# Kernel tuning notes

Measured on AMD Instinct MI355X. Metric: run time of the kernel, lower is better.

Reference implementation:

```python
import math
import jax, jax.numpy as jnp
from jax import lax
import numpy as np

D_MODEL = 1024
BATCH = 16
SEQ = 256
DEPTH = 2
DEC_BATCH = 2
DEC_SEQ = 4096
PAST_LEN = 256

GRID_W = 64
Q_BLOCK = 128
HEAD_DIM = 64
ROPE_THETA = 10000.0
A_HEADS = 4
A_KV_HEADS = 2
A_GROUP = A_HEADS // A_KV_HEADS
A_WIDTH = A_HEADS * HEAD_DIM
B_HEADS = 4
B_QK_DIM = 64
B_V_DIM = 2 * B_QK_DIM
B_WIDTH = B_HEADS * B_V_DIM
C_GROUPS = 4
C_GROUP_DIM = 64
C_WIDTH = C_GROUPS * C_GROUP_DIM
MIX_WIDTH = A_WIDTH + B_WIDTH + C_WIDTH
IN_SIZES = [A_HEADS * HEAD_DIM, A_KV_HEADS * HEAD_DIM, A_KV_HEADS * HEAD_DIM,
            B_HEADS * 2 * B_QK_DIM, B_HEADS * 2 * B_QK_DIM, B_HEADS * B_V_DIM, C_WIDTH]
IN_WIDTH = sum(IN_SIZES)
IN_SPLITS = [int(s) for s in np.cumsum(IN_SIZES)[:-1]]
FFN_DIM = 2816
N_MOD = 9
ALPHA = (2.0 * DEPTH) ** 0.25
BETA = (8.0 * DEPTH) ** -0.25
LN_EPS = 1e-5
RMS_EPS = 1e-6


def layer_norm(x, g, b):
    xf = x.astype(jnp.float32)
    mu = jnp.mean(xf, -1, keepdims=True)
    xc = xf - mu
    var = jnp.mean(xc * xc, -1, keepdims=True)
    return (xc * lax.rsqrt(var + LN_EPS) * g + b).astype(x.dtype)


def rms_norm(x, g):
    xf = x.astype(jnp.float32)
    y = xf * lax.rsqrt(jnp.mean(xf * xf, -1, keepdims=True) + RMS_EPS)
    return (y * g).astype(x.dtype)


def rope_tables(length):
    rows = length // GRID_W
    row = jnp.repeat(jnp.arange(rows), GRID_W).astype(jnp.float32)
    col = jnp.tile(jnp.arange(GRID_W), rows).astype(jnp.float32)
    half = HEAD_DIM // 2
    inv = 1.0 / (ROPE_THETA ** (jnp.arange(0, half, 2, dtype=jnp.float32) / half))
    ar = row[:, None] * inv
    ac = col[:, None] * inv
    cos = jnp.concatenate([jnp.cos(ar), jnp.cos(ar), jnp.cos(ac), jnp.cos(ac)], -1)
    sin = jnp.concatenate([jnp.sin(ar), jnp.sin(ar), jnp.sin(ac), jnp.sin(ac)], -1)
    return cos, sin


def _rot_half(y):
    q = y.shape[-1] // 2
    return jnp.concatenate([-y[..., q:], y[..., :q]], -1)


def apply_rope(x, cos, sin):
    half = HEAD_DIM // 2
    rot = jnp.concatenate([_rot_half(x[..., :half]), _rot_half(x[..., half:])], -1)
    out = x.astype(jnp.float32) * cos[:, None, :] + rot.astype(jnp.float32) * sin[:, None, :]
    return out.astype(x.dtype)


def sweep_queries(fn, q):
    b, length = q.shape[0], q.shape[1]
    nb = length // Q_BLOCK
    qb = jnp.moveaxis(q.reshape((b, nb, Q_BLOCK) + q.shape[2:]), 1, 0)
    out = jnp.moveaxis(lax.map(fn, qb), 0, 1)
    return out.reshape((b, length) + out.shape[3:])


def gqa_attention(q, k, v):
    scale = HEAD_DIM ** -0.5
    def blk(qb):
        s = jnp.einsum('bqhgd,bkhd->bhgqk', qb, k).astype(jnp.float32) * scale
        p = jax.nn.softmax(s, axis=-1)
        return jnp.einsum('bhgqk,bkhd->bqhgd', p.astype(v.dtype), v)
    return sweep_queries(blk, q)


def diff_attention(q, k, v, lam):
    scale = B_QK_DIM ** -0.5
    def blk(qb):
        s = jnp.einsum('bqhcd,bkhcd->bhcqk', qb, k).astype(jnp.float32) * scale
        p = jax.nn.softmax(s, axis=-1)
        w = p[:, :, 0] - lam * p[:, :, 1]
        return jnp.einsum('bhqk,bkhe->bqhe', w.astype(v.dtype), v)
    return sweep_queries(blk, q)


def fourier_mix(u):
    b, length, _ = u.shape
    ug = u.reshape(b, length, C_GROUPS, C_GROUP_DIM).astype(jnp.float32)
    f = jnp.fft.fft2(ug, axes=(1, 3), norm='ortho').real
    return f.reshape(b, length, C_WIDTH).astype(u.dtype)


def token_mix(h, w_in, g_qa, g_ka, lam, lam_init, g_subln, w_fourier, w_out, ctx):
    b, length, _ = h.shape
    proj = h @ w_in
    qa, ka, va, qb, kb, vb, uc = jnp.split(proj, IN_SPLITS, axis=-1)
    qa = rms_norm(qa.reshape(b, length, A_HEADS, HEAD_DIM), g_qa)
    ka = rms_norm(ka.reshape(b, length, A_KV_HEADS, HEAD_DIM), g_ka)
    va = va.reshape(b, length, A_KV_HEADS, HEAD_DIM)
    qb = qb.reshape(b, length, B_HEADS * 2, B_QK_DIM)
    kb = kb.reshape(b, length, B_HEADS * 2, B_QK_DIM)
    vb = vb.reshape(b, length, B_HEADS, B_V_DIM)
    if ctx is None:
        new = (ka, va, kb.reshape(b, length, B_HEADS, 2 * B_QK_DIM), vb)
        ka_all, va_all = ka, va
        kb_all = kb.reshape(b, length, B_HEADS, 2, B_QK_DIM)
        vb_all = vb
    else:
        cos, sin = rope_tables(length)
        qa = apply_rope(qa, cos, sin)
        ka = apply_rope(ka, cos, sin)
        qb = apply_rope(qb, cos, sin)
        kb = apply_rope(kb, cos, sin)
        c_ka, c_va, c_kb, c_vb = ctx
        lc = c_ka.shape[1]
        ka_all = jnp.concatenate([c_ka, ka], 1)
        va_all = jnp.concatenate([c_va, va], 1)
        kb_all = jnp.concatenate([c_kb.reshape(b, lc, B_HEADS, 2, B_QK_DIM),
                                  kb.reshape(b, length, B_HEADS, 2, B_QK_DIM)], 1)
        vb_all = jnp.concatenate([c_vb, vb], 1)
        new = None
    o_a = gqa_attention(qa.reshape(b, length, A_KV_HEADS, A_GROUP, HEAD_DIM), ka_all, va_all)
    o_a = o_a.reshape(b, length, A_WIDTH)
    o_b = diff_attention(qb.reshape(b, length, B_HEADS, 2, B_QK_DIM), kb_all, vb_all, lam)
    o_b = (rms_norm(o_b, g_subln) * (1.0 - lam_init)).reshape(b, length, B_WIDTH)
    o_c = fourier_mix(uc) @ w_fourier
    out = jnp.concatenate([o_a, o_b, o_c], -1) @ w_out
    return out, new


def swiglu(h, w_gu, w_down):
    g, u = jnp.split(h @ w_gu, 2, axis=-1)
    return (jax.nn.silu(g) * u) @ w_down


def trunk(x, cvec, caches, w_mod, b_mod, w_in, g_qa, g_ka, lam_q1, lam_k1, lam_q2, lam_k2,
          g_subln, w_fourier, w_out, w_ffn1_gu, w_ffn1_down, w_ffn2_gu, w_ffn2_down, ln_g, ln_b):
    new_list = []
    for l in range(DEPTH):
        mod = jax.nn.silu(cvec) @ w_mod[l] + b_mod[l]
        sh1, sc1, gt1, sh2, sc2, gt2, sh3, sc3, gt3 = [m[:, None, :] for m in jnp.split(mod, N_MOD, -1)]
        lam_init = 0.8 - 0.6 * math.exp(-0.3 * l)
        lam = (jnp.exp(jnp.sum(lam_q1[l].astype(jnp.float32) * lam_k1[l].astype(jnp.float32)))
               - jnp.exp(jnp.sum(lam_q2[l].astype(jnp.float32) * lam_k2[l].astype(jnp.float32)))
               + lam_init)
        f1 = swiglu(x * (1 + sc1) + sh1, w_ffn1_gu[l], w_ffn1_down[l])
        x = layer_norm(ALPHA * x + 0.5 * gt1 * f1, ln_g[l, 0], ln_b[l, 0])
        ctx = None if caches is None else tuple(cch[:, l] for cch in caches)
        mo, new = token_mix(x * (1 + sc2) + sh2, w_in[l], g_qa[l], g_ka[l], lam, lam_init,
                            g_subln[l], w_fourier[l], w_out[l], ctx)
        x = layer_norm(ALPHA * x + gt2 * mo, ln_g[l, 1], ln_b[l, 1])
        f2 = swiglu(x * (1 + sc3) + sh3, w_ffn2_gu[l], w_ffn2_down[l])
        x = layer_norm(ALPHA * x + 0.5 * gt3 * f2, ln_g[l, 2], ln_b[l, 2])
        if new is not None:
            new_list.append(new)
    return x, new_list


def setup_inputs(seed: int = 0) -> dict:
    key = jax.random.key(seed)
    ks = jax.random.split(key, 32)
    f32 = jnp.float32
    nrm = lambda k, s: jax.random.normal(k, s, f32)
    d = D_MODEL
    return {
        "x_prompt": nrm(ks[0], (BATCH, SEQ, d)),
        "x_sample": nrm(ks[1], (DEC_BATCH, DEC_SEQ, d)),
        "cache_a_k": nrm(ks[2], (DEC_BATCH, DEPTH, PAST_LEN, A_KV_HEADS, HEAD_DIM)),
        "cache_a_v": nrm(ks[3], (DEC_BATCH, DEPTH, PAST_LEN, A_KV_HEADS, HEAD_DIM)),
        "cache_b_k": nrm(ks[4], (DEC_BATCH, DEPTH, PAST_LEN, B_HEADS, 2 * B_QK_DIM)),
        "cache_b_v": nrm(ks[5], (DEC_BATCH, DEPTH, PAST_LEN, B_HEADS, B_V_DIM)),
        "c": nrm(ks[6], (DEC_BATCH, d)),
        "c_ctx": nrm(ks[7], (d,)),
        "w_mod": nrm(ks[8], (DEPTH, d, N_MOD * d)) * (0.5 * d ** -0.5),
        "b_mod": nrm(ks[9], (DEPTH, N_MOD * d)) * 0.01,
        "w_in": nrm(ks[10], (DEPTH, d, IN_WIDTH)) * d ** -0.5,
        "g_qa": 1.0 + 0.02 * nrm(ks[11], (DEPTH, HEAD_DIM)),
        "g_ka": 1.0 + 0.02 * nrm(ks[12], (DEPTH, HEAD_DIM)),
        "lam_q1": 0.1 * nrm(ks[13], (DEPTH, B_QK_DIM)),
        "lam_k1": 0.1 * nrm(ks[14], (DEPTH, B_QK_DIM)),
        "lam_q2": 0.1 * nrm(ks[15], (DEPTH, B_QK_DIM)),
        "lam_k2": 0.1 * nrm(ks[16], (DEPTH, B_QK_DIM)),
        "g_subln": 1.0 + 0.02 * nrm(ks[17], (DEPTH, B_V_DIM)),
        "w_fourier": nrm(ks[18], (DEPTH, C_WIDTH, C_WIDTH)) * C_WIDTH ** -0.5,
        "w_out": nrm(ks[19], (DEPTH, MIX_WIDTH, d)) * (BETA * MIX_WIDTH ** -0.5),
        "w_ffn1_gu": nrm(ks[20], (DEPTH, d, 2 * FFN_DIM)) * d ** -0.5,
        "w_ffn1_down": nrm(ks[21], (DEPTH, FFN_DIM, d)) * (BETA * FFN_DIM ** -0.5),
        "w_ffn2_gu": nrm(ks[22], (DEPTH, d, 2 * FFN_DIM)) * d ** -0.5,
        "w_ffn2_down": nrm(ks[23], (DEPTH, FFN_DIM, d)) * (BETA * FFN_DIM ** -0.5),
        "ln_g": 1.0 + 0.02 * nrm(ks[24], (DEPTH, 3, d)),
        "ln_b": 0.02 * nrm(ks[25], (DEPTH, 3, d)),
    }


def reference(x_prompt, x_sample, cache_a_k, cache_a_v, cache_b_k, cache_b_v, c, c_ctx,
              w_mod, b_mod, w_in, g_qa, g_ka, lam_q1, lam_k1, lam_q2, lam_k2, g_subln,
              w_fourier, w_out, w_ffn1_gu, w_ffn1_down, w_ffn2_gu, w_ffn2_down, ln_g, ln_b):
    weights = (w_mod, b_mod, w_in, g_qa, g_ka, lam_q1, lam_k1, lam_q2, lam_k2, g_subln,
               w_fourier, w_out, w_ffn1_gu, w_ffn1_down, w_ffn2_gu, w_ffn2_down, ln_g, ln_b)
    y_prompt, new = trunk(x_prompt, c_ctx[None, :], None, *weights)
    new_a_k = jnp.stack([n[0] for n in new], axis=1)
    new_a_v = jnp.stack([n[1] for n in new], axis=1)
    new_b_k = jnp.stack([n[2] for n in new], axis=1)
    new_b_v = jnp.stack([n[3] for n in new], axis=1)
    y_sample, _ = trunk(x_sample, c, (cache_a_k, cache_a_v, cache_b_k, cache_b_v), *weights)
    return (y_prompt, y_sample, new_a_k, new_a_v, new_b_k, new_b_v)
```

## Files before the change

kernel.hip:

```cpp
#include <hip/hip_runtime.h>
#include <hip/hip_cooperative_groups.h>
#include <cstdio>
#include <cstdint>
namespace cg = cooperative_groups;

#ifndef MK_PER_PHASE
#define MK_PER_PHASE 0
#endif

#define DI __device__ __forceinline__
#define LAS __attribute__((address_space(3)))
typedef unsigned short bf16_t;
typedef short bf16x8 __attribute__((ext_vector_type(8)));
typedef short s16x4 __attribute__((ext_vector_type(4)));
typedef float f32x4 __attribute__((ext_vector_type(4)));
typedef float f32x16 __attribute__((ext_vector_type(16)));
typedef unsigned u32x4 __attribute__((ext_vector_type(4)));
typedef unsigned u32x2 __attribute__((ext_vector_type(2)));
typedef __bf16 bf16x2_t __attribute__((ext_vector_type(2)));
typedef float f32x2_t __attribute__((ext_vector_type(2)));

DI unsigned pk2(float lo, float hi) { f32x2_t v = {lo, hi}; bf16x2_t b = __builtin_convertvector(v, bf16x2_t); return __builtin_bit_cast(unsigned, b); }
DI bf16_t f2bf(float f) { return (bf16_t)(pk2(f, 0.f) & 0xffffu); }
DI int otid() { int t = threadIdx.x; asm volatile("" : "+v"(t)); return t; }
DI float wave_sum(float v) { v += __shfl_xor(v, 1); v += __shfl_xor(v, 2); v += __shfl_xor(v, 4); v += __shfl_xor(v, 8); v += __shfl_xor(v, 16); v += __shfl_xor(v, 32); return v; }

constexpr int T = 12288, TP = 4096, D = 1024, FF = 2816, NIN = 2560, LKS = 4352;
constexpr float ALPHA = 1.41421356237f;
constexpr float QSCALE = 0.125f * 1.44269504089f;

constexpr size_t al256(size_t x) { return (x + 255) & ~(size_t)255; }
constexpr size_t WS_CTL = 0;
constexpr size_t WS_MOD = 16384;
constexpr size_t WS_ROPE = WS_MOD + al256(2 * 3 * 9216 * 4);
constexpr size_t WS_DFTP = WS_ROPE + 8192;
constexpr size_t WS_DFTS = WS_DFTP + 256 * 512 * 2;
constexpr size_t WS_WGU1 = WS_DFTS + (size_t)4096 * 8192 * 2;
constexpr size_t WS_WD1 = WS_WGU1 + (size_t)5632 * 1024 * 2;
constexpr size_t WS_WIN = WS_WD1 + (size_t)1024 * 2816 * 2;
constexpr size_t WS_WOUT = WS_WIN + (size_t)2560 * 1024 * 2;
constexpr size_t WS_WGU2 = WS_WOUT + (size_t)1024 * 1024 * 2;
constexpr size_t WS_WD2 = WS_WGU2 + (size_t)5632 * 1024 * 2;
constexpr size_t WS_X = WS_WD2 + (size_t)1024 * 2816 * 2;
// ... 39 lines not shown
        int wgid = (int)L; { const int q = nwg / NXCD, r = nwg % NXCD, xcd = wgid % NXCD, off = wgid / NXCD; wgid = (xcd < r ? xcd * (q + 1) : r * (q + 1) + (xcd - r) * q) + off; }
        const int nig = WGM * nN, gid = wgid / nig, fm = gid * WGM, gsz = (nM - fm) < WGM ? (nM - fm) : WGM;
        u.pm = fm + ((wgid % nig) % gsz); u.pn = (wgid % nig) / gsz; u.ko = 0; return true;
    }
};
struct FourOrder {
    int G, c, total, mode;
    DI bool next(int i, Unit& u) const {
        const int L = i * G + c - (mode ? 32 : 0); if (L < 0 || L >= total) return false;
        u.ko = 0;
        if (mode == 0) { u.pm = L >> 1; u.pn = L & 1; } else { u.pm = 0; u.pn = L; }
        return true;
    }
};

template <class Epi, class Sched, bool ALIGN_EPI, bool SP2>
DI void gemm_phase(LAS unsigned char* lds, const Gemm g, const Sched& S, const Epi& E) {
    int tid = threadIdx.x; asm volatile("" : "+v"(tid));
    const int wid = __builtin_amdgcn_readfirstlane(tid >> 6), lane = tid & 63, wr = wid >> 2, wc = wid & 3, fr = lane & 15, fq = lane >> 4;
    const int K = g.K, nt = K / BK, ld = g.ld;
    unsigned voffA[2], voffB[2];
#pragma unroll
    for (int i = 0; i < 2; ++i) { int R, C; stage_rc(tid * 16 + i * 8192, R, C); const int Rb = (R & ~31) + perm32(R & 31);
        voffA[i] = (unsigned)(R * ld + C) * 2u; voffB[i] = (unsigned)(Rb * ld + C) * 2u; }
    const size_t kstep = (size_t)(BK * 2);
    const size_t hstep = (size_t)HALF * ld * 2;
    const size_t tstep = 2 * hstep;
    const unsigned ldsw = (unsigned)wid * 1024u;
    const int aoff = lds_byte(wr * 64 + fr, fq * 8), boff = lds_byte(wc * 32 + fr, fq * 8);
#define PG8_SA(b, h) (((b) * 2 + (h)) * HTB)
#define PG8_SB(b, h) ((4 + (b) * 2 + (h)) * HTB)
#define PG8_STAGE(bufoff, gbase, voff) do { _Pragma("unroll") for (int _i = 0; _i < 2; ++_i) \
        __builtin_amdgcn_global_load_lds((const unsigned*)((const char*)(gbase) + (voff)[_i]), (LAS unsigned*)(lds + (bufoff) + ldsw + _i * 8192), 16, 0, 0); } while (0)
#define PG8_LDA(dst, b, h) do { _Pragma("unroll") for (int m = 0; m < 4; ++m) _Pragma("unroll") for (int k = 0; k < 2; ++k) dst[m][k] = *(const LAS bf16x8*)(lds + PG8_SA(b, h) + aoff + m * 2048 + k * 1024); } while (0)
#define PG8_LDB(dst, b, h) do { _Pragma("unroll") for (int n = 0; n < 2; ++n) _Pragma("unroll") for (int k = 0; k < 2; ++k) dst[n][k] = *(const LAS bf16x8*)(lds + PG8_SB(b, h) + boff + n * 2048 + k * 1024); } while (0)
#define PG8_MMA(ai, bj, At, Bt) do { __builtin_amdgcn_s_setprio(1); _Pragma("unroll") for (int m = 0; m < 4; ++m) _Pragma("unroll") for (int n = 0; n < 2; ++n) _Pragma("unroll") for (int k = 0; k < 2; ++k) \
        acc[ai][bj][m][n] = __builtin_amdgcn_mfma_f32_16x16x32_bf16(Bt[n][k], At[m][k], acc[ai][bj][m][n], 0, 0, 0); __builtin_amdgcn_s_setprio(0); } while (0)
#define PG8_WAIT_V(n) asm volatile("s_waitcnt vmcnt(" #n ")" ::: "memory")
#define PG8_WAIT_L(n) asm volatile("s_waitcnt lgkmcnt(" #n ")" ::: "memory")
#define PG8_BAR __builtin_amdgcn_s_barrier()
#define PG8_SCHED __builtin_amdgcn_sched_barrier(0)
    Unit cur, nxt; int ui = 0;
    if (!S.next(0, cur)) return;
    f32x4 acc[2][2][4][2];
#pragma unroll
    for (int a = 0; a < 2; ++a)
#pragma unroll
        for (int b = 0; b < 2; ++b)
#pragma unroll
            for (int m = 0; m < 4; ++m)
#pragma unroll
                for (int n = 0; n < 2; ++n) acc[a][b][m][n] = (f32x4){0.f, 0.f, 0.f, 0.f};
    bf16x8 At[4][2], B0[2][2], B1[2][2];
    const char* cA = (const char*)g.A + (size_t)cur.pm * tstep + (size_t)cur.ko * 2; const char* cB = (const char*)g.Bt + (size_t)cur.pn * tstep + (size_t)cur.ko * 2;
    if constexpr (SP2) {
        PG8_STAGE(PG8_SB(0, 0), cB, voffB); PG8_STAGE(PG8_SB(0, 1), cB + hstep, voffB); PG8_STAGE(PG8_SA(0, 0), cA, voffA); PG8_STAGE(PG8_SA(0, 1), cA + hstep, voffA);
        if (wr == 1) PG8_BAR;
        PG8_WAIT_V(2); PG8_BAR;
        PG8_STAGE(PG8_SB(1, 0), cB + kstep, voffB); PG8_STAGE(PG8_SA(1, 0), cA + kstep, voffA); PG8_STAGE(PG8_SB(1, 1), cB + hstep + kstep, voffB);
        PG8_WAIT_V(6); PG8_BAR;
    } else {
        PG8_STAGE(PG8_SB(0, 0), cB, voffB); PG8_STAGE(PG8_SA(0, 0), cA, voffA); PG8_STAGE(PG8_SB(0, 1), cB + hstep, voffB); PG8_STAGE(PG8_SA(0, 1), cA + hstep, voffA);
        if (wr == 1) PG8_BAR;
        PG8_WAIT_V(4); PG8_BAR;
        PG8_STAGE(PG8_SB(1, 0), cB + kstep, voffB); PG8_STAGE(PG8_SA(1, 0), cA + kstep, voffA); PG8_STAGE(PG8_SB(1, 1), cB + hstep + kstep, voffB);
        PG8_WAIT_V(6); PG8_BAR;
    }
    for (;;) {
        const bool has_next = S.next(ui + 1, nxt);
        const char* nA = has_next ? (const char*)g.A + (size_t)nxt.pm * tstep + (size_t)nxt.ko * 2 : cA; const char* nB = has_next ? (const char*)g.Bt + (size_t)nxt.pn * tstep + (size_t)nxt.ko * 2 : cB;
        for (int t = 0; t < nt; t += 2) {
            const bool last = (t == nt - 2);
            const char* a1 = cA + (size_t)(t + 1) * kstep;
            const char* a2 = last ? nA : cA + (size_t)(t + 2) * kstep; const char* b2 = last ? nB : cB + (size_t)(t + 2) * kstep;
            const char* a3 = a2 + kstep; const char* b3 = b2 + kstep;
            if constexpr (SP2) {
            PG8_LDB(B0, 0, 0); PG8_LDB(B1, 0, 1); PG8_SCHED; PG8_LDA(At, 0, 0); PG8_STAGE(PG8_SA(1, 1), a1 + hstep, voffA);
            PG8_WAIT_V(8); PG8_WAIT_L(0); PG8_BAR; PG8_MMA(0, 0, At, B0); PG8_MMA(0, 1, At, B1); PG8_BAR; PG8_SCHED;
            PG8_LDA(At, 0, 1); PG8_STAGE(PG8_SB(0, 0), b2, voffB); PG8_STAGE(PG8_SB(0, 1), b2 + hstep, voffB); PG8_STAGE(PG8_SA(0, 0), a2, voffA);
            PG8_WAIT_V(8); PG8_WAIT_L(0); PG8_BAR; PG8_MMA(1, 0, At, B0); PG8_MMA(1, 1, At, B1); PG8_BAR; PG8_SCHED;
            PG8_LDB(B0, 1, 0); PG8_LDB(B1, 1, 1); PG8_SCHED; PG8_LDA(At, 1, 0); PG8_STAGE(PG8_SA(0, 1), a2 + hstep, voffA);
            PG8_WAIT_V(8); PG8_WAIT_L(0); PG8_BAR; PG8_MMA(0, 0, At, B0); PG8_MMA(0, 1, At, B1); PG8_BAR; PG8_SCHED;
            PG8_LDA(At, 1, 1); PG8_STAGE(PG8_SB(1, 0), b3, voffB); PG8_STAGE(PG8_SB(1, 1), b3 + hstep, voffB); PG8_STAGE(PG8_SA(1, 0), a3, voffA);
            PG8_WAIT_V(8); PG8_WAIT_L(0); PG8_BAR; PG8_MMA(1, 0, At, B0); PG8_MMA(1, 1, At, B1); PG8_BAR; PG8_SCHED;
            } else {
// ... 35 lines not shown
#undef PG8_SA
#undef PG8_SB
#undef PG8_STAGE
#undef PG8_LDA
#undef PG8_LDB
#undef PG8_MMA
#undef PG8_WAIT_V
#undef PG8_WAIT_L
#undef PG8_BAR
#undef PG8_SCHED
}

DI int mod_of_row_tile(int pm) { return pm < 16 ? 0 : 1 + ((pm - 16) >> 4); }

struct EpiGU {
    bf16_t* ACT;
    DI void operator()(const f32x4 (&acc)[2][2][4][2], const Unit& u, int wr, int wc, int fr_in, int fq_in) const {
        int fr = fr_in, fq = fq_in; asm volatile("" : "+v"(fr), "+v"(fq));
#pragma unroll
        for (int ai = 0; ai < 2; ++ai)
#pragma unroll
            for (int m = 0; m < 4; ++m) {
                const int row = u.pm * 256 + ai * 128 + wr * 64 + m * 16 + fr;
                float o[8];
#pragma unroll
                for (int n = 0; n < 2; ++n)
#pragma unroll
                    for (int j = 0; j < 4; ++j) { const float gg = acc[ai][0][m][n][j], uu = acc[ai][1][m][n][j];
                        const float sg = gg * __builtin_amdgcn_rcpf(1.f + __builtin_amdgcn_exp2f(-1.44269504089f * gg)); o[n * 4 + j] = sg * uu; }
                u32x4 w; w.x = pk2(o[0], o[1]); w.y = pk2(o[2], o[3]); w.z = pk2(o[4], o[5]); w.w = pk2(o[6], o[7]);
                *(u32x4*)(ACT + (size_t)row * FF + u.pn * 128 + wc * 32 + fq * 8) = w;
            }
    }
};

struct EpiRes {
    const float* srcP; const float* srcS; float* X; const float* gate; float coef;
    DI void operator()(const f32x4 (&acc)[2][2][4][2], const Unit& u, int wr, int wc, int fr_in, int fq_in) const {
        int fr = fr_in, fq = fq_in; asm volatile("" : "+v"(fr), "+v"(fq));
        const float* gt = gate + mod_of_row_tile(u.pm) * 9216;
        f32x4 gv[2][2];
#pragma unroll
        for (int bj = 0; bj < 2; ++bj)
// ... 78 lines not shown
                int b, pos;
                if (prompt) { b = row >> 8; pos = row & 255; } else { const int rs = row - TP; b = rs >> 12; pos = rs & 4095; }
                float v[2][8];
#pragma unroll
                for (int bj = 0; bj < 2; ++bj)
#pragma unroll
                    for (int n = 0; n < 2; ++n)
#pragma unroll
                        for (int j = 0; j < 4; ++j) v[bj][n * 4 + j] = acc[ai][bj][m][n][j];
                if (do_norm) {
                    float ss = 0.f;
#pragma unroll
                    for (int bj = 0; bj < 2; ++bj)
#pragma unroll
                        for (int e = 0; e < 8; ++e) ss += v[bj][e] * v[bj][e];
                    ss += __shfl_xor(ss, 16); ss += __shfl_xor(ss, 32);
                    const float rs_ = rsqrtf(ss * (1.f / 64.f) + 1e-6f);
#pragma unroll
                    for (int bj = 0; bj < 2; ++bj)
#pragma unroll
                        for (int e = 0; e < 8; ++e) v[bj][e] = v[bj][e] * rs_ * gp[bj * 32 + e];
                }
                if (prompt && !is_q) {
                    float* op;
                    if (t == 1) op = out + (wc < 2 ? 12582912 : 13631488) + ((size_t)((b * 2 + l) * 256 + pos)) * 128 + (wc & 1) * 64;
                    else if (t < 6) op = out + 14680064 + ((size_t)((b * 2 + l) * 256 + pos)) * 512 + ((t - 4) * 4 + wc) * 64;
                    else op = out + 18874368 + ((size_t)((b * 2 + l) * 256 + pos)) * 512 + (t - 6) * 256 + wc * 64;
#pragma unroll
                    for (int bj = 0; bj < 2; ++bj) {
                        *(f32x4*)(op + bj * 32 + fq * 8) = (f32x4){v[bj][0], v[bj][1], v[bj][2], v[bj][3]};
                        *(f32x4*)(op + bj * 32 + fq * 8 + 4) = (f32x4){v[bj][4], v[bj][5], v[bj][6], v[bj][7]};
                    }
                }
                if (do_rope) {
#pragma unroll
                    for (int bj = 0; bj < 2; ++bj) {
                        const int pv_ = bj == 0 ? (pos >> 6) : (pos & 63);
                        const float* rp = rope + (pv_ * 16 + (fq & 1) * 8) * 2;
#pragma unroll
                        for (int e = 0; e < 8; ++e) {
                            const float cc = rp[2 * e], sn = rp[2 * e + 1];
                            const float other = __shfl_xor(v[bj][e], 32);
                            v[bj][e] = v[bj][e] * cc + (fq < 2 ? -other : other) * sn;
                        }
                    }
                }
                if (is_v) {
                    bf16_t* base; size_t pitch;
                    if (t == 1) { const int kvh = wc - 2; if (prompt) { base = VAP + (size_t)(b * 2 + kvh) * 64 * 256 + pos; pitch = 256; } else { base = VAS + (size_t)(b * 2 + kvh) * 64 * LKS + 256 + pos; pitch = LKS; } }
                    else { const int hh = (t - 6) * 2 + (wc >> 1); const int d0 = (wc & 1) * 64;
                        if (prompt) { base = VBP + ((size_t)(b * 4 + hh) * 128 + d0) * 256 + pos; pitch = 256; } else { base = VBS + ((size_t)(b * 4 + hh) * 128 + d0) * LKS + 256 + pos; pitch = LKS; } }
#pragma unroll
                    for (int bj = 0; bj < 2; ++bj)
#pragma unroll
                        for (int e = 0; e < 8; ++e) base[(size_t)(bj * 32 + fq * 8 + e) * pitch] = f2bf(v[bj][e]);
                } else {
                    bf16_t* op;
// ... 54 lines not shown
        f32x16 s0, s1;
        { const float nm = -mrun;
#pragma unroll
          for (int i = 0; i < 16; ++i) { s0[i] = nm; s1[i] = nm; } }
#pragma unroll
        for (int s = 0; s < 4; ++s) {
            const bf16x8 k0 = *(const LAS bf16x8*)(cb + r * KROW + (16 * s + 8 * h) * 2);
            const bf16x8 k1 = *(const LAS bf16x8*)(cb + (32 + r) * KROW + (16 * s + 8 * h) * 2);
            s0 = __builtin_amdgcn_mfma_f32_32x32x16_bf16(k0, qf[s], s0, 0, 0, 0);
            s1 = __builtin_amdgcn_mfma_f32_32x32x16_bf16(k1, qf[s], s1, 0, 0, 0);
        }
        float mxa[8];
#pragma unroll
        for (int i = 0; i < 8; ++i) mxa[i] = fmaxf(fmaxf(s0[2 * i], s0[2 * i + 1]), fmaxf(s1[2 * i], s1[2 * i + 1]));
        float mx = fmaxf(fmaxf(fmaxf(mxa[0], mxa[1]), fmaxf(mxa[2], mxa[3])), fmaxf(fmaxf(mxa[4], mxa[5]), fmaxf(mxa[6], mxa[7])));
        mx = fmaxf(mx, __shfl_xor(mx, 32));
        if (__builtin_amdgcn_ballot_w64(mx > 8.f) != 0ull) {
            const float dlt = fmaxf(mx, 0.f);
            const float alpha = __builtin_amdgcn_exp2f(-dlt);
            mrun += dlt; lrun *= alpha;
#pragma unroll
            for (int db = 0; db < NDB; ++db)
#pragma unroll
                for (int i = 0; i < 16; ++i) o[db][i] *= alpha;
#pragma unroll
            for (int i = 0; i < 16; ++i) { s0[i] -= dlt; s1[i] -= dlt; }
        }
        f32x2_t rs2 = {0.f, 0.f};
#pragma unroll
        for (int i = 0; i < 16; ++i) { s0[i] = __builtin_amdgcn_exp2f(s0[i]); s1[i] = __builtin_amdgcn_exp2f(s1[i]); }
#pragma unroll
// ... 10 lines not shown
#pragma unroll
                for (int db = 0; db < NDB; ++db) {
                    const LAS unsigned char* vp = cb + KBYTES + (32 * db + r) * VROW + (32 * kb + 16 * s2 + 4 * h) * 2;
                    const u32x2 lo = *(const LAS u32x2*)vp, hi = *(const LAS u32x2*)(vp + 16);
                    const u32x4 vw = {lo.x, lo.y, hi.x, hi.y};
                    o[db] = __builtin_amdgcn_mfma_f32_32x32x16_bf16(__builtin_bit_cast(bf16x8, vw), pf, o[db], 0, 0, 0);
                }
                    }
        if (more) {
            *(LAS u32x4*)(nb + kwoff) = kreg;
#pragma unroll
            for (int i = 0; i < NV; ++i) { *(LAS u32x2*)(nb + vwoff + i * 64 * VROW) = (u32x2){vreg[i].x, vreg[i].y}; *(LAS u32x2*)(nb + vwoff + i * 64 * VROW + 8) = (u32x2){vreg[i].z, vreg[i].w}; }
        }
        __syncthreads();
    }
    lrun += __shfl_xor(lrun, 32);
    const float inv = 1.f / lrun;
    bf16_t* orow = O + (size_t)(wave * 32 + r) * opitch;
#pragma unroll
    for (int db = 0; db < NDB; ++db)
#pragma unroll
        for (int g = 0; g < 4; ++g) {
            u32x2 w; w.x = pk2(o[db][4 * g] * inv, o[db][4 * g + 1] * inv); w.y = pk2(o[db][4 * g + 2] * inv, o[db][4 * g + 3] * inv);
            *(u32x2*)(orow + 32 * db + 8 * g + 4 * h) = w;
        }
}

template <int MODE> DI int srccol(int np) {
    if (MODE == 1) { const int pn = np >> 8, j = np & 255; return j < 128 ? 128 * pn + j : FF + 128 * pn + (j - 128); }
    if (MODE == 2) { const int t = np >> 8, p = np & 255; return 256 * t + 64 * ((p >> 5) & 3) + 32 * (p >> 7) + (p & 31); }
    return np;
}
DI void tr_item(const float* __restrict__ src, int Nsrc, int mode, int n0, int k0, bf16_t* __restrict__ dst, int ldd, LAS float* tile, int tid) {
    const int nn = tid & 63, kq = tid >> 6;
    int sc0, sc1;
    if (mode == 1) { sc0 = srccol<1>(n0 + nn); sc1 = srccol<1>(n0 + nn + 64); } else if (mode == 2) { sc0 = srccol<2>(n0 + nn); sc1 = srccol<2>(n0 + nn + 64); } else { sc0 = n0 + nn; sc1 = n0 + nn + 64; }
    float v0[8], v1[8];
#pragma unroll
    for (int i = 0; i < 8; ++i) { const float* rp = src + (size_t)(k0 + kq + 8 * i) * Nsrc; v0[i] = rp[sc0]; v1[i] = rp[sc1]; }
#pragma unroll
    for (int i = 0; i < 8; ++i) { tile[(kq + 8 * i) * 129 + nn] = v0[i]; tile[(kq + 8 * i) * 129 + nn + 64] = v1[i]; }
    __syncthreads();
    const int n2 = tid >> 3, kc = tid & 7;
#pragma unroll
    for (int hh = 0; hh < 2; ++hh) {
        const int nr = n2 + 64 * hh;
        u32x4 w;
        w.x = pk2(tile[(8 * kc + 0) * 129 + nr], tile[(8 * kc + 1) * 129 + nr]); w.y = pk2(tile[(8 * kc + 2) * 129 + nr], tile[(8 * kc + 3) * 129 + nr]);
        w.z = pk2(tile[(8 * kc + 4) * 129 + nr], tile[(8 * kc + 5) * 129 + nr]); w.w = pk2(tile[(8 * kc + 6) * 129 + nr], tile[(8 * kc + 7) * 129 + nr]);
        *(u32x4*)(dst + (size_t)(n0 + nr) * ldd + k0 + 8 * kc) = w;
    }
    __syncthreads();
}

DI void convert_layer(KP a, int l, LAS unsigned char* lds) {
    unsigned char* ws = a->ws; const int tid = otid(), G = gridDim.x;
    LAS float* tile = (LAS float*)(lds + 32768);
    LAS float* t64 = (LAS float*)(lds + 98304);
    __syncthreads();
    if (tid < 64) t64[tid] = cospif((float)tid * (1.f / 32.f));
    __syncthreads();
    for (int it = blockIdx.x; it < 2464; it += G) {
        const float* src; bf16_t* dst; int Nsrc, nkt, ldd, mode, j;
        if (it < 704) { j = it; src = a->in[20] + (size_t)l * D * 2 * FF; Nsrc = 2 * FF; nkt = 16; dst = (bf16_t*)(ws + WS_WGU1); ldd = D; mode = 1; }
        else if (it < 1056) { j = it - 704; src = a->in[21] + (size_t)l * FF * D; Nsrc = D; nkt = 44; dst = (bf16_t*)(ws + WS_WD1); ldd = FF; mode = 0; }
        else if (it < 1312) { j = it - 1056; src = a->in[10] + (size_t)l * D * 2304; Nsrc = 2304; nkt = 16; dst = (bf16_t*)(ws + WS_WIN); ldd = D; mode = 2; }
        else if (it < 1408) { j = it - 1312; src = a->in[19] + (size_t)l * D * D; Nsrc = D; nkt = 12; dst = (bf16_t*)(ws + WS_WOUT); ldd = D; mode = 0; }
        else if (it < 2112) { j = it - 1408; src = a->in[22] + (size_t)l * D * 2 * FF; Nsrc = 2 * FF; nkt = 16; dst = (bf16_t*)(ws + WS_WGU2); ldd = D; mode = 1; }
        else { j = it - 2112; src = a->in[23] + (size_t)l * FF * D; Nsrc = D; nkt = 44; dst = (bf16_t*)(ws + WS_WD2); ldd = FF; mode = 0; }
        tr_item(src, Nsrc, mode, (j / nkt) * 128, (j % nkt) * 64, dst, ldd, tile, tid);
    }
    { bf16_t* WinT = (bf16_t*)(ws + WS_WIN); LAS float* wt = tile;
      for (int it = blockIdx.x; it < 128; it += G) {
          const int cs = it & 1, kb = (it >> 1) & 15, g = it >> 5;
#pragma unroll
          for (int e = 0; e < 8; ++e) { const int idx = tid + 512 * e, kd = idx >> 6, cc = idx & 63; wt[kd * 65 + cc] = a->in[10][((size_t)l * D + kb * 64 + kd) * 2304 + 2048 + g * 64 + cc]; }
          __syncthreads();
          const int kd = tid & 63, kq = tid >> 6;
          float acc[8];
#pragma unroll
          for (int e = 0; e < 8; ++e) acc[e] = 0.f;
          for (int cc = 0; cc < 64; ++cc) {
              const float x = wt[kd * 65 + cc];
#pragma unroll
              for (int e = 0; e < 8; ++e) { const int idx = ((kq * 8 + e) * cc - (cs ? 16 : 0)) & 63; acc[e] += x * t64[idx]; }
// ... 90 lines not shown
      __syncthreads(); }
    convert_layer(a, 0, lds);
}

DI void p_modulate0(KP a) {
    const float* MOD = (const float*)(a->ws + WS_MOD); bf16_t* H = (bf16_t*)(a->ws + WS_H);
    for (int i = blockIdx.x * 512 + otid(); i < T * 128; i += gridDim.x * 512) {
        const int row = i >> 7, c0 = (i & 127) * 8;
        const float* sp = (row < TP) ? a->in[0] + (size_t)row * D : a->in[1] + (size_t)(row - TP) * D;
        const float* md = MOD + (size_t)(row < TP ? 0 : 1 + ((row - TP) >> 12)) * 9216;
        float v[8];
#pragma unroll
        for (int q = 0; q < 2; ++q) { const f32x4 x = *(const f32x4*)(sp + c0 + 4 * q), sh = *(const f32x4*)(md + c0 + 4 * q), sc = *(const f32x4*)(md + 1024 + c0 + 4 * q);
#pragma unroll
            for (int e = 0; e < 4; ++e) v[4 * q + e] = x[e] * (1.f + sc[e]) + sh[e]; }
        u32x4 w; w.x = pk2(v[0], v[1]); w.y = pk2(v[2], v[3]); w.z = pk2(v[4], v[5]); w.w = pk2(v[6], v[7]);
        *(u32x4*)(H + (size_t)row * D + c0) = w;
    }
}

DI void p_layernorm(const float* X, float* xo, bf16_t* H, const float* g, const float* bta, const float* modn  ) {
    const int tid = otid(), wave = tid >> 6, lane = tid & 63;
    for (int row = blockIdx.x * 8 + wave; row < T; row += gridDim.x * 8) {
        f32x4 v[4];
#pragma unroll
        for (int i = 0; i < 4; ++i) v[i] = *(const f32x4*)(X + (size_t)row * D + i * 256 + lane * 4);
        float s = 0.f;
#pragma unroll
        for (int i = 0; i < 4; ++i) s += (v[i][0] + v[i][1]) + (v[i][2] + v[i][3]);
        const float mean = wave_sum(s) * (1.f / 1024.f);
        float q = 0.f;
#pragma unroll
        for (int i = 0; i < 4; ++i) { v[i] = v[i] - mean; q += (v[i][0] * v[i][0] + v[i][1] * v[i][1]) + (v[i][2] * v[i][2] + v[i][3] * v[i][3]); }
        const float rstd = rsqrtf(wave_sum(q) * (1.f / 1024.f) + 1e-5f);
        const float* md = modn ? modn + (size_t)(row < TP ? 0 : 1 + ((row - TP) >> 12)) * 9216 : nullptr;
#pragma unroll
        for (int i = 0; i < 4; ++i) {
            const int c = i * 256 + lane * 4;
            const f32x4 y = v[i] * rstd * *(const f32x4*)(g + c) + *(const f32x4*)(bta + c);
            *(f32x4*)(xo + (size_t)row * D + c) = y;
            if (md) { const f32x4 sh = *(const f32x4*)(md + c), sc = *(const f32x4*)(md + 1024 + c);
                u32x2 w; w.x = pk2(y[0] * (1.f + sc[0]) + sh[0], y[1] * (1.f + sc[1]) + sh[1]); w.y = pk2(y[2] * (1.f + sc[2]) + sh[2], y[3] * (1.f + sc[3]) + sh[3]);
                *(u32x2*)(H + (size_t)row * D + c) = w; }
        }
    }
}

DI void p_combine(KP a, int l) {
    const int tid = otid(), wave = tid >> 6, lane = tid & 63;
    const bf16_t* OBT = (const bf16_t*)(a->ws + WS_H); bf16_t* MIX = (bf16_t*)(a->ws + WS_MIX);
    const float lam_init = (l == 0) ? 0.2f : (0.8f - 0.6f * 0.74081822068f);
    const float d1 = wave_sum(a->in[13][l * 64 + lane] * a->in[14][l * 64 + lane]), d2 = wave_sum(a->in[15][l * 64 + lane] * a->in[16][l * 64 + lane]);
    const float lam = expf(d1) - expf(d2) + lam_init;
    const float g0 = a->in[17][l * 128 + 2 * lane] * (1.f - lam_init), g1 = a->in[17][l * 128 + 2 * lane + 1] * (1.f - lam_init);
    for (int row = blockIdx.x * 8 + wave; row < T; row += gridDim.x * 8) {
#pragma unroll
        for (int hb = 0; hb < 4; ++hb) {
            const unsigned w1 = *(const unsigned*)(OBT + (size_t)row * D + hb * 256 + 2 * lane), w2 = *(const unsigned*)(OBT + (size_t)row * D + hb * 256 + 128 + 2 * lane);
// ... 86 lines not shown
    XcdBarrier xbar = xcd_barrier_post((unsigned*)(ws + WS_CTL) + 64, misc + 8);
    const int ph_lo = a0->ph_lo, ph_hi = a0->ph_hi;
    int redo = 0;
    for (int ph = ph_lo; ph < ph_hi; ++ph) {
        const int tid = otid();
        KP a = a0; asm volatile("" : "+s"(a));
        int kbit; if (ph < 2) kbit = ph; else { const int k_ = (ph - 2) % 11; kbit = (k_ == 0 || k_ == 8) ? 2 : (k_ == 1 || k_ == 9 || k_ == 6) ? 3 : (k_ == 2 || k_ == 7 || k_ == 10) ? 4 : (k_ == 3) ? 5 : (k_ == 4) ? 7 : 8; }
        const int rep = redo;
        {
        if (ph == 0) { if (PHM(0)) p0_prologue(a, lds); }
        else if (ph == 1) { if (PHM(1)) p_modulate0(a); }
        else {
            const int l = (ph - 2) / 11, k = (ph - 2) % 11;
            const float* modl = MOD + (size_t)l * 3 * 9216;
            if (k == 0 || k == 8) { if (PHM(2)) {
                pg8::Gemm g{H, (const bf16_t*)(ws + (k == 0 ? WS_WGU1 : WS_WGU2)), D, D}; pg8::StaticOrder S; S.init(T, 2 * FF, G, c);
                pg8::EpiGU E{ACT};
                pg8::gemm_phase<pg8::EpiGU, pg8::StaticOrder, true, true>(lds, g, S, E); }
            } else if (k == 1 || k == 9 || k == 6) { if (PHM(3)) {
                pg8::Gemm g; pg8::EpiRes E;
                if (k == 6) { g = pg8::Gemm{MIX, (const bf16_t*)(ws + WS_WOUT), D, D}; E = pg8::EpiRes{X, X + (size_t)TP * D, X, modl + 5 * 1024, 1.0f}; }
                else { g = pg8::Gemm{ACT, (const bf16_t*)(ws + (k == 1 ? WS_WD1 : WS_WD2)), FF, FF};
                    const bool first = (l == 0 && k == 1);
                    E = pg8::EpiRes{first ? a->in[0] : X, first ? a->in[1] : X + (size_t)TP * D, X, modl + (k == 1 ? 2 : 8) * 1024, 0.5f}; }
                pg8::StaticOrder S; S.init(T, D, G, c);
                pg8::gemm_phase<pg8::EpiRes, pg8::StaticOrder, true, true>(lds, g, S, E); }
            } else if (k == 2 || k == 7 || k == 10) { if (PHM(4)) {
                const int which = (k == 2) ? 0 : (k == 7 ? 1 : 2);
                const float* lg = a->in[24] + (size_t)(l * 3 + which) * D; const float* lb = a->in[25] + (size_t)(l * 3 + which) * D;
                const bool final_ = (l == 1 && k == 10);
                const float* modn = (k == 2) ? modl + 3 * 1024 : (k == 7) ? modl + 6 * 1024 : (final_ ? nullptr : MOD + (size_t)(l + 1) * 3 * 9216);
                p_layernorm(X, final_ ? a->out : X, H, lg, lb, modn);
                if (k == 10 && l == 0) convert_layer(a, 1, lds); }
            } else if (k == 3) { if (PHM(5)) {
                pg8::Gemm g{H, (const bf16_t*)(ws + WS_WIN), D, D}; pg8::StaticOrder S; S.init(T, NIN, G, c);
                pg8::EpiIn E{l, a->in[11], a->in[12], a->out, ws};
                pg8::gemm_phase<pg8::EpiIn, pg8::StaticOrder, true, true>(lds, g, S, E); }
            } else if (k == 4) {
                if (PHM(6) && (rep == 0 || ((PROBE_MASK >> 6) & 1))) {
#pragma clang loop unroll(disable)
                    for (int pass = 0; pass < 2; ++pass) {
                        const bool sp = pass == 0;
                        pg8::Gemm g{(const bf16_t*)(ws + (sp ? WS_DFTS : WS_DFTP)), (const bf16_t*)(ws + (sp ? WS_UTS : WS_UTP)), sp ? 8192 : 512, sp ? 8192 : 512};
                        pg8::FourOrder S{G, c, sp ? 32 : 16, pass}; pg8::EpiFour E{MIX, pass};
                        pg8::gemm_phase<pg8::EpiFour, pg8::FourOrder, true, true>(lds, g, S, E);
                    }
                }
// ... 72 lines not shown
```

Measured before the change: 2.008 ms.

## Run SwiGLU gate/up GEMMs in FP8 with scaled MFMA and fp8 activations

Converts the gate/up weights and the normalized activations feeding both SwiGLU GEMMs to FP8 with fixed power-of-two scales, and switches those GEMMs to the 16x16x128 scaled MFMA. The epilogue undoes the scaling. This halves the operand bytes and raises matrix throughput for the largest GEMMs, at the cost of lower precision and possible saturation with fixed scales. It also replaces shuffles with ds_swizzle/bpermute, uses inline asm with m0 for LDS-direct loads, and disables unrolling of the k-loop.

```diff
diff --git a/kernel.hip b/kernel.hip
--- a/kernel.hip
+++ b/kernel.hip
@@ -18,15 +18,21 @@
 typedef unsigned u32x4 __attribute__((ext_vector_type(4)));
 typedef unsigned u32x2 __attribute__((ext_vector_type(2)));
 typedef __bf16 bf16x2_t __attribute__((ext_vector_type(2)));
+typedef int v4i_t __attribute__((ext_vector_type(4)));
+typedef int v8i_t __attribute__((ext_vector_type(8)));
 typedef float f32x2_t __attribute__((ext_vector_type(2)));
 
 DI unsigned pk2(float lo, float hi) { f32x2_t v = {lo, hi}; bf16x2_t b = __builtin_convertvector(v, bf16x2_t); return __builtin_bit_cast(unsigned, b); }
+DI unsigned pk4f8(float a, float b, float c, float d) { int w = 0; w = __builtin_amdgcn_cvt_pk_fp8_f32(a, b, w, false); w = __builtin_amdgcn_cvt_pk_fp8_f32(c, d, w, true); return (unsigned)w; }
 DI bf16_t f2bf(float f) { return (bf16_t)(pk2(f, 0.f) & 0xffffu); }
 DI int otid() { int t = threadIdx.x; asm volatile("" : "+v"(t)); return t; }
-DI float wave_sum(float v) { v += __shfl_xor(v, 1); v += __shfl_xor(v, 2); v += __shfl_xor(v, 4); v += __shfl_xor(v, 8); v += __shfl_xor(v, 16); v += __shfl_xor(v, 32); return v; }
+template <int M> DI float shx(float v) { return __builtin_bit_cast(float, __builtin_amdgcn_ds_swizzle(__builtin_bit_cast(int, v), 0x1f | (M << 10))); }
+DI float shx32(float v) { const int l = otid() & 63; return __builtin_bit_cast(float, __builtin_amdgcn_ds_bpermute((l ^ 32) << 2, __builtin_bit_cast(int, v))); }
+DI float wave_sum(float v) { v += shx<1>(v); v += shx<2>(v); v += shx<4>(v); v += shx<8>(v); v += shx<16>(v); v += shx32(v); return v; }
 
 constexpr int T = 12288, TP = 4096, D = 1024, FF = 2816, NIN = 2560, LKS = 4352;
 constexpr float ALPHA = 1.41421356237f;
+constexpr float H8_SCALE = 16.f, WGU8_SCALE = 256.f;
 constexpr float QSCALE = 0.125f * 1.44269504089f;
 
 constexpr size_t al256(size_t x) { return (x + 255) & ~(size_t)255; }
@@ -96,11 +102,12 @@
     }
 };
 
-template <class Epi, class Sched, bool ALIGN_EPI, bool SP2>
+template <class Epi, class Sched, bool ALIGN_EPI, bool SP2, bool F8 = false>
 DI void gemm_phase(LAS unsigned char* lds, const Gemm g, const Sched& S, const Epi& E) {
     int tid = threadIdx.x; asm volatile("" : "+v"(tid));
     const int wid = __builtin_amdgcn_readfirstlane(tid >> 6), lane = tid & 63, wr = wid >> 2, wc = wid & 3, fr = lane & 15, fq = lane >> 4;
-    const int K = g.K, nt = K / BK, ld = g.ld;
+    int K = g.K; asm volatile("" : "+s"(K));
+    const int nt = K / BK, ld = g.ld;
     unsigned voffA[2], voffB[2];
 #pragma unroll
     for (int i = 0; i < 2; ++i) { int R, C; stage_rc(tid * 16 + i * 8192, R, C); const int Rb = (R & ~31) + perm32(R & 31);
@@ -109,15 +116,21 @@
     const size_t hstep = (size_t)HALF * ld * 2;
     const size_t tstep = 2 * hstep;
     const unsigned ldsw = (unsigned)wid * 1024u;
+    const unsigned ldsbase = (unsigned)(size_t)lds + ldsw;
     const int aoff = lds_byte(wr * 64 + fr, fq * 8), boff = lds_byte(wc * 32 + fr, fq * 8);
 #define PG8_SA(b, h) (((b) * 2 + (h)) * HTB)
 #define PG8_SB(b, h) ((4 + (b) * 2 + (h)) * HTB)
-#define PG8_STAGE(bufoff, gbase, voff) do { _Pragma("unroll") for (int _i = 0; _i < 2; ++_i) \
-        __builtin_amdgcn_global_load_lds((const unsigned*)((const char*)(gbase) + (voff)[_i]), (LAS unsigned*)(lds + (bufoff) + ldsw + _i * 8192), 16, 0, 0); } while (0)
-#define PG8_LDA(dst, b, h) do { _Pragma("unroll") for (int m = 0; m < 4; ++m) _Pragma("unroll") for (int k = 0; k < 2; ++k) dst[m][k] = *(const LAS bf16x8*)(lds + PG8_SA(b, h) + aoff + m * 2048 + k * 1024); } while (0)
-#define PG8_LDB(dst, b, h) do { _Pragma("unroll") for (int n = 0; n < 2; ++n) _Pragma("unroll") for (int k = 0; k < 2; ++k) dst[n][k] = *(const LAS bf16x8*)(lds + PG8_SB(b, h) + boff + n * 2048 + k * 1024); } while (0)
-#define PG8_MMA(ai, bj, At, Bt) do { __builtin_amdgcn_s_setprio(1); _Pragma("unroll") for (int m = 0; m < 4; ++m) _Pragma("unroll") for (int n = 0; n < 2; ++n) _Pragma("unroll") for (int k = 0; k < 2; ++k) \
-        acc[ai][bj][m][n] = __builtin_amdgcn_mfma_f32_16x16x32_bf16(Bt[n][k], At[m][k], acc[ai][bj][m][n], 0, 0, 0); __builtin_amdgcn_s_setprio(0); } while (0)
+#define PG8_STAGE(bufoff, gbase, voff) do { _Pragma("unroll") for (int _i = 0; _i < 2; ++_i) { unsigned _keep; \
+        asm volatile("s_mov_b32 %0, m0\n\ts_mov_b32 m0, %2\n\ts_nop 0\n\tglobal_load_lds_dwordx4 %1, %3\n\ts_mov_b32 m0, %0" : "=&s"(_keep) \
+                     : "v"((voff)[_i]), "s"(ldsbase + (unsigned)((bufoff) + _i * 8192)), "s"((const char*)(gbase)) : "memory"); } } while (0)
+#define PG8_LDA(dst, b, h) do { _Pragma("unroll") for (int m = 0; m < 4; ++m) { if constexpr (F8) { const v4i_t lo_ = *(const LAS v4i_t*)(lds + PG8_SA(b, h) + aoff + m * 2048), hi_ = *(const LAS v4i_t*)(lds + PG8_SA(b, h) + aoff + m * 2048 + 1024); \
+        dst##8[m] = __builtin_shufflevector(lo_, hi_, 0, 1, 2, 3, 4, 5, 6, 7); } else { _Pragma("unroll") for (int k = 0; k < 2; ++k) dst[m][k] = *(const LAS bf16x8*)(lds + PG8_SA(b, h) + aoff + m * 2048 + k * 1024); } } } while (0)
+#define PG8_LDB(dst, b, h) do { _Pragma("unroll") for (int n = 0; n < 2; ++n) { if constexpr (F8) { const v4i_t lo_ = *(const LAS v4i_t*)(lds + PG8_SB(b, h) + boff + n * 2048), hi_ = *(const LAS v4i_t*)(lds + PG8_SB(b, h) + boff + n * 2048 + 1024); \
+        dst##8[n] = __builtin_shufflevector(lo_, hi_, 0, 1, 2, 3, 4, 5, 6, 7); } else { _Pragma("unroll") for (int k = 0; k < 2; ++k) dst[n][k] = *(const LAS bf16x8*)(lds + PG8_SB(b, h) + boff + n * 2048 + k * 1024); } } } while (0)
+#define PG8_MMA(ai, bj, At, Bt) do { __builtin_amdgcn_s_setprio(1); _Pragma("unroll") for (int m = 0; m < 4; ++m) _Pragma("unroll") for (int n = 0; n < 2; ++n) { \
+        if constexpr (F8) { acc[ai][bj][m][n] = __builtin_amdgcn_mfma_scale_f32_16x16x128_f8f6f4(Bt##8[n], At##8[m], acc[ai][bj][m][n], 0, 0, 0, 0, 0, 0); } \
+        else { _Pragma("unroll") for (int k = 0; k < 2; ++k) acc[ai][bj][m][n] = __builtin_amdgcn_mfma_f32_16x16x32_bf16(Bt[n][k], At[m][k], acc[ai][bj][m][n], 0, 0, 0); } } \
+        __builtin_amdgcn_s_setprio(0); } while (0)
 #define PG8_WAIT_V(n) asm volatile("s_waitcnt vmcnt(" #n ")" ::: "memory")
 #define PG8_WAIT_L(n) asm volatile("s_waitcnt lgkmcnt(" #n ")" ::: "memory")
 #define PG8_BAR __builtin_amdgcn_s_barrier()
@@ -134,6 +147,7 @@
 #pragma unroll
                 for (int n = 0; n < 2; ++n) acc[a][b][m][n] = (f32x4){0.f, 0.f, 0.f, 0.f};
     bf16x8 At[4][2], B0[2][2], B1[2][2];
+    v8i_t At8[4], B08[2], B18[2];
     const char* cA = (const char*)g.A + (size_t)cur.pm * tstep + (size_t)cur.ko * 2; const char* cB = (const char*)g.Bt + (size_t)cur.pn * tstep + (size_t)cur.ko * 2;
     if constexpr (SP2) {
         PG8_STAGE(PG8_SB(0, 0), cB, voffB); PG8_STAGE(PG8_SB(0, 1), cB + hstep, voffB); PG8_STAGE(PG8_SA(0, 0), cA, voffA); PG8_STAGE(PG8_SA(0, 1), cA + hstep, voffA);
@@ -151,6 +165,7 @@
     for (;;) {
         const bool has_next = S.next(ui + 1, nxt);
         const char* nA = has_next ? (const char*)g.A + (size_t)nxt.pm * tstep + (size_t)nxt.ko * 2 : cA; const char* nB = has_next ? (const char*)g.Bt + (size_t)nxt.pn * tstep + (size_t)nxt.ko * 2 : cB;
+#pragma clang loop unroll(disable)
         for (int t = 0; t < nt; t += 2) {
             const bool last = (t == nt - 2);
             const char* a1 = cA + (size_t)(t + 1) * kstep;
@@ -216,7 +231,7 @@
 DI int mod_of_row_tile(int pm) { return pm < 16 ? 0 : 1 + ((pm - 16) >> 4); }
 
 struct EpiGU {
-    bf16_t* ACT;
+    bf16_t* ACT; float osc;
     DI void operator()(const f32x4 (&acc)[2][2][4][2], const Unit& u, int wr, int wc, int fr_in, int fq_in) const {
         int fr = fr_in, fq = fq_in; asm volatile("" : "+v"(fr), "+v"(fq));
 #pragma unroll
@@ -228,7 +243,7 @@
 #pragma unroll
                 for (int n = 0; n < 2; ++n)
 #pragma unroll
-                    for (int j = 0; j < 4; ++j) { const float gg = acc[ai][0][m][n][j], uu = acc[ai][1][m][n][j];
+                    for (int j = 0; j < 4; ++j) { const float gg = acc[ai][0][m][n][j] * osc, uu = acc[ai][1][m][n][j] * osc;
                         const float sg = gg * __builtin_amdgcn_rcpf(1.f + __builtin_amdgcn_exp2f(-1.44269504089f * gg)); o[n * 4 + j] = sg * uu; }
                 u32x4 w; w.x = pk2(o[0], o[1]); w.y = pk2(o[2], o[3]); w.z = pk2(o[4], o[5]); w.w = pk2(o[6], o[7]);
                 *(u32x4*)(ACT + (size_t)row * FF + u.pn * 128 + wc * 32 + fq * 8) = w;
@@ -337,7 +352,7 @@
                     for (int bj = 0; bj < 2; ++bj)
 #pragma unroll
                         for (int e = 0; e < 8; ++e) ss += v[bj][e] * v[bj][e];
-                    ss += __shfl_xor(ss, 16); ss += __shfl_xor(ss, 32);
+                    ss += shx<16>(ss); ss += shx32(ss);
                     const float rs_ = rsqrtf(ss * (1.f / 64.f) + 1e-6f);
 #pragma unroll
                     for (int bj = 0; bj < 2; ++bj)
@@ -363,7 +378,7 @@
 #pragma unroll
                         for (int e = 0; e < 8; ++e) {
                             const float cc = rp[2 * e], sn = rp[2 * e + 1];
-                            const float other = __shfl_xor(v[bj][e], 32);
+                            const float other = shx32(v[bj][e]);
                             v[bj][e] = v[bj][e] * cc + (fq < 2 ? -other : other) * sn;
                         }
                     }
@@ -448,7 +463,7 @@
 #pragma unroll
         for (int i = 0; i < 8; ++i) mxa[i] = fmaxf(fmaxf(s0[2 * i], s0[2 * i + 1]), fmaxf(s1[2 * i], s1[2 * i + 1]));
         float mx = fmaxf(fmaxf(fmaxf(mxa[0], mxa[1]), fmaxf(mxa[2], mxa[3])), fmaxf(fmaxf(mxa[4], mxa[5]), fmaxf(mxa[6], mxa[7])));
-        mx = fmaxf(mx, __shfl_xor(mx, 32));
+        mx = fmaxf(mx, shx32(mx));
         if (__builtin_amdgcn_ballot_w64(mx > 8.f) != 0ull) {
             const float dlt = fmaxf(mx, 0.f);
             const float alpha = __builtin_amdgcn_exp2f(-dlt);
@@ -489,7 +504,7 @@
         }
         __syncthreads();
     }
-    lrun += __shfl_xor(lrun, 32);
+    lrun += shx32(lrun);
     const float inv = 1.f / lrun;
     bf16_t* orow = O + (size_t)(wave * 32 + r) * opitch;
 #pragma unroll
@@ -506,7 +521,7 @@
     if (MODE == 2) { const int t = np >> 8, p = np & 255; return 256 * t + 64 * ((p >> 5) & 3) + 32 * (p >> 7) + (p & 31); }
     return np;
 }
-DI void tr_item(const float* __restrict__ src, int Nsrc, int mode, int n0, int k0, bf16_t* __restrict__ dst, int ldd, LAS float* tile, int tid) {
+DI void tr_item(const float* __restrict__ src, int Nsrc, int mode, int n0, int k0, bf16_t* __restrict__ dst, int ldd, LAS float* tile, int tid, bool f8) {
     const int nn = tid & 63, kq = tid >> 6;
     int sc0, sc1;
     if (mode == 1) { sc0 = srccol<1>(n0 + nn); sc1 = srccol<1>(n0 + nn + 64); } else if (mode == 2) { sc0 = srccol<2>(n0 + nn); sc1 = srccol<2>(n0 + nn + 64); } else { sc0 = n0 + nn; sc1 = n0 + nn + 64; }
@@ -520,10 +535,16 @@
 #pragma unroll
     for (int hh = 0; hh < 2; ++hh) {
         const int nr = n2 + 64 * hh;
-        u32x4 w;
-        w.x = pk2(tile[(8 * kc + 0) * 129 + nr], tile[(8 * kc + 1) * 129 + nr]); w.y = pk2(tile[(8 * kc + 2) * 129 + nr], tile[(8 * kc + 3) * 129 + nr]);
-        w.z = pk2(tile[(8 * kc + 4) * 129 + nr], tile[(8 * kc + 5) * 129 + nr]); w.w = pk2(tile[(8 * kc + 6) * 129 + nr], tile[(8 * kc + 7) * 129 + nr]);
-        *(u32x4*)(dst + (size_t)(n0 + nr) * ldd + k0 + 8 * kc) = w;
+        float t8[8];
+#pragma unroll
+        for (int e = 0; e < 8; ++e) t8[e] = tile[(8 * kc + e) * 129 + nr];
+        if (f8) {
+            u32x2 w; w.x = pk4f8(t8[0] * WGU8_SCALE, t8[1] * WGU8_SCALE, t8[2] * WGU8_SCALE, t8[3] * WGU8_SCALE); w.y = pk4f8(t8[4] * WGU8_SCALE, t8[5] * WGU8_SCALE, t8[6] * WGU8_SCALE, t8[7] * WGU8_SCALE);
+            *(u32x2*)((unsigned char*)dst + (size_t)(n0 + nr) * ldd + k0 + 8 * kc) = w;
+        } else {
+            u32x4 w; w.x = pk2(t8[0], t8[1]); w.y = pk2(t8[2], t8[3]); w.z = pk2(t8[4], t8[5]); w.w = pk2(t8[6], t8[7]);
+            *(u32x4*)(dst + (size_t)(n0 + nr) * ldd + k0 + 8 * kc) = w;
+        }
     }
     __syncthreads();
 }
@@ -543,7 +564,7 @@
         else if (it < 1408) { j = it - 1312; src = a->in[19] + (size_t)l * D * D; Nsrc = D; nkt = 12; dst = (bf16_t*)(ws + WS_WOUT); ldd = D; mode = 0; }
         else if (it < 2112) { j = it - 1408; src = a->in[22] + (size_t)l * D * 2 * FF; Nsrc = 2 * FF; nkt = 16; dst = (bf16_t*)(ws + WS_WGU2); ldd = D; mode = 1; }
         else { j = it - 2112; src = a->in[23] + (size_t)l * FF * D; Nsrc = D; nkt = 44; dst = (bf16_t*)(ws + WS_WD2); ldd = FF; mode = 0; }
-        tr_item(src, Nsrc, mode, (j / nkt) * 128, (j % nkt) * 64, dst, ldd, tile, tid);
+        tr_item(src, Nsrc, mode, (j / nkt) * 128, (j % nkt) * 64, dst, ldd, tile, tid, mode == 1);
     }
     { bf16_t* WinT = (bf16_t*)(ws + WS_WIN); LAS float* wt = tile;
       for (int it = blockIdx.x; it < 128; it += G) {
@@ -664,12 +685,12 @@
         for (int q = 0; q < 2; ++q) { const f32x4 x = *(const f32x4*)(sp + c0 + 4 * q), sh = *(const f32x4*)(md + c0 + 4 * q), sc = *(const f32x4*)(md + 1024 + c0 + 4 * q);
 #pragma unroll
             for (int e = 0; e < 4; ++e) v[4 * q + e] = x[e] * (1.f + sc[e]) + sh[e]; }
-        u32x4 w; w.x = pk2(v[0], v[1]); w.y = pk2(v[2], v[3]); w.z = pk2(v[4], v[5]); w.w = pk2(v[6], v[7]);
-        *(u32x4*)(H + (size_t)row * D + c0) = w;
-    }
-}
-
-DI void p_layernorm(const float* X, float* xo, bf16_t* H, const float* g, const float* bta, const float* modn  ) {
+        u32x2 w; w.x = pk4f8(v[0] * H8_SCALE, v[1] * H8_SCALE, v[2] * H8_SCALE, v[3] * H8_SCALE); w.y = pk4f8(v[4] * H8_SCALE, v[5] * H8_SCALE, v[6] * H8_SCALE, v[7] * H8_SCALE);
+        *(u32x2*)((unsigned char*)H + (size_t)row * D + c0) = w;
+    }
+}
+
+DI void p_layernorm(const float* X, float* xo, bf16_t* H, const float* g, const float* bta, const float* modn  , bool f8) {
     const int tid = otid(), wave = tid >> 6, lane = tid & 63;
     for (int row = blockIdx.x * 8 + wave; row < T; row += gridDim.x * 8) {
         f32x4 v[4];
@@ -690,8 +711,9 @@
             const f32x4 y = v[i] * rstd * *(const f32x4*)(g + c) + *(const f32x4*)(bta + c);
             *(f32x4*)(xo + (size_t)row * D + c) = y;
             if (md) { const f32x4 sh = *(const f32x4*)(md + c), sc = *(const f32x4*)(md + 1024 + c);
-                u32x2 w; w.x = pk2(y[0] * (1.f + sc[0]) + sh[0], y[1] * (1.f + sc[1]) + sh[1]); w.y = pk2(y[2] * (1.f + sc[2]) + sh[2], y[3] * (1.f + sc[3]) + sh[3]);
-                *(u32x2*)(H + (size_t)row * D + c) = w; }
+                const float h0 = y[0] * (1.f + sc[0]) + sh[0], h1 = y[1] * (1.f + sc[1]) + sh[1], h2 = y[2] * (1.f + sc[2]) + sh[2], h3 = y[3] * (1.f + sc[3]) + sh[3];
+                if (f8) *(unsigned*)((unsigned char*)H + (size_t)row * D + c) = pk4f8(h0 * H8_SCALE, h1 * H8_SCALE, h2 * H8_SCALE, h3 * H8_SCALE);
+                else { u32x2 w; w.x = pk2(h0, h1); w.y = pk2(h2, h3); *(u32x2*)(H + (size_t)row * D + c) = w; } }
         }
     }
 }
@@ -808,9 +830,9 @@
             const int l = (ph - 2) / 11, k = (ph - 2) % 11;
             const float* modl = MOD + (size_t)l * 3 * 9216;
             if (k == 0 || k == 8) { if (PHM(2)) {
-                pg8::Gemm g{H, (const bf16_t*)(ws + (k == 0 ? WS_WGU1 : WS_WGU2)), D, D}; pg8::StaticOrder S; S.init(T, 2 * FF, G, c);
-                pg8::EpiGU E{ACT};
-                pg8::gemm_phase<pg8::EpiGU, pg8::StaticOrder, true, true>(lds, g, S, E); }
+                pg8::Gemm g{H, (const bf16_t*)(ws + (k == 0 ? WS_WGU1 : WS_WGU2)), D / 2, D / 2}; pg8::StaticOrder S; S.init(T, 2 * FF, G, c);
+                pg8::EpiGU E{ACT, 1.f / (H8_SCALE * WGU8_SCALE)};
+                pg8::gemm_phase<pg8::EpiGU, pg8::StaticOrder, true, true, true>(lds, g, S, E); }
             } else if (k == 1 || k == 9 || k == 6) { if (PHM(3)) {
                 pg8::Gemm g; pg8::EpiRes E;
                 if (k == 6) { g = pg8::Gemm{MIX, (const bf16_t*)(ws + WS_WOUT), D, D}; E = pg8::EpiRes{X, X + (size_t)TP * D, X, modl + 5 * 1024, 1.0f}; }
@@ -824,7 +846,7 @@
                 const float* lg = a->in[24] + (size_t)(l * 3 + which) * D; const float* lb = a->in[25] + (size_t)(l * 3 + which) * D;
                 const bool final_ = (l == 1 && k == 10);
                 const float* modn = (k == 2) ? modl + 3 * 1024 : (k == 7) ? modl + 6 * 1024 : (final_ ? nullptr : MOD + (size_t)(l + 1) * 3 * 9216);
-                p_layernorm(X, final_ ? a->out : X, H, lg, lb, modn);
+                p_layernorm(X, final_ ? a->out : X, H, lg, lb, modn, which != 0);
                 if (k == 10 && l == 0) convert_layer(a, 1, lds); }
             } else if (k == 3) { if (PHM(5)) {
                 pg8::Gemm g{H, (const bf16_t*)(ws + WS_WIN), D, D}; pg8::StaticOrder S; S.init(T, NIN, G, c);
```

After: 1.854 ms. 1.08x faster.
